# Optimization experiments

Measured on AMD Instinct MI355X. Metric: run time of the kernel, lower is better.

The kernel has to match this reference:

```python
import jax, jax.numpy as jnp
from jax import lax
import numpy as np

D_MODEL = 2048
BATCH = 4
SEQ = 4096
DEPTH = 4

CTX_LEN = 256
GRID_W = 64
EPS = 1e-6
F_MIN = 1e-30
N_MOD = 6

HEAD_DIM = 128
ATTN_HEADS = 8
ATTN_KV_HEADS = 2
ATTN_GROUP = ATTN_HEADS // ATTN_KV_HEADS
ATTN_Q_BLOCK = 128
ROPE_THETA = 10000.0
ATTN_Q_W = ATTN_HEADS * HEAD_DIM
ATTN_KV_W = ATTN_KV_HEADS * HEAD_DIM

HG_HEADS = 4
HG_DK = 128
HG_DV = 128
HG_CHUNK = 16
HG_K_W = HG_HEADS * HG_DK
HG_V_W = HG_HEADS * HG_DV

SG_GROUPS = 4
SG_DIM = 128
SG_CHUNK = 128
SG_W = SG_GROUPS * SG_DIM

D_MIX = ATTN_Q_W + HG_V_W + SG_W
IN_SIZES = (ATTN_Q_W, ATTN_KV_W, ATTN_KV_W, HG_K_W, HG_K_W, HG_K_W, HG_V_W, HG_V_W, SG_W, SG_W)
IN_COLS = 5120

D_FF = 5632
CONV_W = 3


def rms_norm(x, g):
    xf = x.astype(jnp.float32)
    y = xf * lax.rsqrt(jnp.mean(xf * xf, axis=-1, keepdims=True) + EPS)
    return (y * g.astype(jnp.float32)).astype(x.dtype)


def axial_rope_tables(n_tokens):
    rows = n_tokens // GRID_W
    row = jnp.repeat(jnp.arange(rows, dtype=jnp.float32), GRID_W)
    col = jnp.tile(jnp.arange(GRID_W, dtype=jnp.float32), rows)
    n_freq = HEAD_DIM // 4
    inv = ROPE_THETA ** (-jnp.arange(n_freq, dtype=jnp.float32) / n_freq)
    ang = jnp.concatenate([row[:, None] * inv, col[:, None] * inv], axis=-1)
    return jnp.cos(ang), jnp.sin(ang)


def apply_rope(x, cos, sin):
    xf = x.astype(jnp.float32).reshape(*x.shape[:-1], HEAD_DIM // 2, 2)
    x1, x2 = xf[..., 0], xf[..., 1]
    cs, sn = cos[None, :, None, :], sin[None, :, None, :]
    out = jnp.stack([x1 * cs - x2 * sn, x1 * sn + x2 * cs], axis=-1)
    return out.reshape(x.shape).astype(x.dtype)


def gqa_softmax(q, k, v):
    s = jnp.einsum('bqkgd,bskd->bkgqs', q, k).astype(jnp.float32) * (HEAD_DIM ** -0.5)
    p = jax.nn.softmax(s, axis=-1).astype(v.dtype)
    return jnp.einsum('bkgqs,bskd->bqkgd', p, v)


def latent_attention(q, k_all, v_all):
    B, T, H, Dh = q.shape
    nb = T // ATTN_Q_BLOCK
    qb = q.reshape(B, nb, ATTN_Q_BLOCK, ATTN_KV_HEADS, ATTN_GROUP, Dh).transpose(1, 0, 2, 3, 4, 5)
    o = lax.map(lambda qblk: gqa_softmax(qblk, k_all, v_all), qb)
    return o.transpose(1, 0, 2, 3, 4, 5).reshape(B, T, H * Dh)


def context_attention(q, k, v):
    B, L, H, Dh = q.shape
    o = gqa_softmax(q.reshape(B, L, ATTN_KV_HEADS, ATTN_GROUP, Dh), k, v)
    return o.reshape(B, L, H * Dh)


def hgrn_lower_bounds(lb_param):
    p = jax.nn.softmax(lb_param.astype(jnp.float32), axis=1)
    return jnp.cumsum(p, axis=1) - p[:, :1]


def hgrn2_gates(f_raw, lb):
    z = f_raw.astype(jnp.float32)
    lb = lb.reshape(HG_HEADS, HG_DK)
    f = lb + (1.0 - lb) * jax.nn.sigmoid(z)
    log_f = jnp.log(jnp.maximum(f, F_MIN))
    k = (1.0 - lb) * jax.nn.sigmoid(-z)
    return log_f, k


def gla_chunkwise(q, k, v, log_f, s0):
    B, T, H, K = q.shape
    V = v.shape[-1]
    C = HG_CHUNK
    N = T // C
    q, k, log_f = [a.reshape(B, N, C, H, K) for a in (q, k, log_f)]
    v = v.reshape(B, N, C, H, V)
    b = jnp.cumsum(log_f, axis=2)
    tri = jnp.tril(jnp.ones((C, C), dtype=bool))[None, None, :, :, None, None]
    diff = b[:, :, :, None] - b[:, :, None, :]
    decay = jnp.where(tri, jnp.exp(jnp.where(tri, diff, 0.0)), 0.0)
    scores = jnp.einsum('bnthk,bnshk,bntshk->bnhts', q, k, decay)
    o_intra = jnp.einsum('bnhts,bnshv->bnthv', scores, v)
    b_last = b[:, :, -1]
    q_dec = q * jnp.exp(b)
    k_dec = k * jnp.exp(b_last[:, :, None] - b)

    def step(S, xs):
        qd, kd, vv, dl = xs
        o = jnp.einsum('bthk,bhkv->bthv', qd, S)
        S = S * dl[..., None] + jnp.einsum('bthk,bthv->bhkv', kd, vv)
        return S, o

    xs = tuple(jnp.moveaxis(a, 1, 0) for a in (q_dec, k_dec, v, jnp.exp(b_last)))
    s_fin, o_inter = lax.scan(step, s0, xs)
    o = o_intra + jnp.moveaxis(o_inter, 0, 1)
    return o.reshape(B, T, H, V), s_fin


def hgrn2_direction(q_l, i_l, f_l, q_c, i_c, f_c, lb):
    B = q_l.shape[0]
    s0 = jnp.zeros((B, HG_HEADS, HG_DK, HG_DV), jnp.float32)
    logf_c, k_c = hgrn2_gates(f_c, lb)
    o_c, s_ctx = gla_chunkwise(q_c, k_c, i_c, logf_c, s0)
    logf_l, k_l = hgrn2_gates(f_l, lb)
    o_l, _ = gla_chunkwise(q_l, k_l, i_l, logf_l, s_ctx)
    return o_l, o_c


def spatial_gating(u, v, norm_g, w_s, b_s):
    B, T, _ = u.shape
    N = T // SG_CHUNK
    u = jax.nn.gelu(u)
    v = rms_norm(jax.nn.gelu(v).reshape(B, T, SG_GROUPS, SG_DIM), norm_g.reshape(SG_GROUPS, SG_DIM))
    v = v.reshape(B, N, SG_CHUNK, SG_GROUPS, SG_DIM)
    mixed = jnp.einsum('gts,bnsgd->bntgd', w_s, v) + b_s.T[:, :, None]
    return u * mixed.reshape(B, T, SG_W)


def conv_ffn(h, w_up, conv_w, conv_b, w_down):
    T = h.shape[1]
    up = h @ w_up
    pad = jnp.pad(up, ((0, 0), (CONV_W // 2, CONV_W // 2), (0, 0)))
    y = conv_b + sum(pad[:, j:j + T] * conv_w[j] for j in range(CONV_W))
    gate, val = jnp.split(y, 2, axis=-1)
    return (jax.nn.silu(gate) * val) @ w_down


def token_mixers(h, hc, w_in, q_g, k_g, lb_f, lb_b, hg_g, sg_g, sg_w, sg_b, cos, sin, need_ctx):
    B, T, _ = h.shape
    L = hc.shape[1]
    splits = np.cumsum(IN_SIZES)[:-1].tolist()
    (aq, ak, av, hq, hff, hfb, hi, hgt, su, sv) = jnp.split(h @ w_in, splits, axis=-1)
    (aqc, akc, avc, hqc, hffc, hfbc, hic, hgtc, suc, svc) = jnp.split(hc @ w_in, splits, axis=-1)

    q = apply_rope(rms_norm(aq.reshape(B, T, ATTN_HEADS, HEAD_DIM), q_g), cos, sin)
    k = apply_rope(rms_norm(ak.reshape(B, T, ATTN_KV_HEADS, HEAD_DIM), k_g), cos, sin)
    v = av.reshape(B, T, ATTN_KV_HEADS, HEAD_DIM)
    kc = rms_norm(akc.reshape(B, L, ATTN_KV_HEADS, HEAD_DIM), k_g)
    vc = avc.reshape(B, L, ATTN_KV_HEADS, HEAD_DIM)
    attn = latent_attention(q, jnp.concatenate([k, kc], axis=1), jnp.concatenate([v, vc], axis=1))

    def heads(a, d):
        return a.astype(jnp.float32).reshape(a.shape[0], a.shape[1], -1, d)
    flip = lambda a: jnp.flip(a, axis=1)
    q_l, i_l = jax.nn.silu(heads(hq, HG_DK)), heads(hi, HG_DV)
    q_c, i_c = jax.nn.silu(heads(hqc, HG_DK)), heads(hic, HG_DV)
    ff_l, fb_l, ff_c, fb_c = heads(hff, HG_DK), heads(hfb, HG_DK), heads(hffc, HG_DK), heads(hfbc, HG_DK)
    o_f, oc_f = hgrn2_direction(q_l, i_l, ff_l, q_c, i_c, ff_c, lb_f)
    o_b, oc_b = hgrn2_direction(flip(q_l), flip(i_l), flip(fb_l), flip(q_c), flip(i_c), flip(fb_c), lb_b)
    hg_out = (rms_norm(o_f + flip(o_b), hg_g).reshape(B, T, HG_V_W)
              * jax.nn.silu(hgt.astype(jnp.float32))).astype(h.dtype)

    sg = spatial_gating(su, sv, sg_g, sg_w, sg_b)

    mix = jnp.concatenate([attn, hg_out, sg], axis=-1)
    if not need_ctx:
        return mix, None
    qc = rms_norm(aqc.reshape(B, L, ATTN_HEADS, HEAD_DIM), q_g)
    attn_c = context_attention(qc, kc, vc)
    hg_c = (rms_norm(oc_f + flip(oc_b), hg_g).reshape(B, L, HG_V_W)
            * jax.nn.silu(hgtc.astype(jnp.float32))).astype(hc.dtype)
    sg_c = spatial_gating(suc, svc, sg_g, sg_w, sg_b)
    mix_c = jnp.concatenate([attn_c, hg_c, sg_c], axis=-1)
    return mix, mix_c


def setup_inputs(seed: int = 0) -> dict:
    key = jax.random.key(seed)
    ks = jax.random.split(key, 24)
    nrm = lambda k, shape, s: jax.random.normal(k, shape, jnp.float32) * s
    L = DEPTH
    return {
        "x": nrm(ks[0], (BATCH, SEQ, D_MODEL), 1.0),
        "c": nrm(ks[1], (BATCH, D_MODEL), 1.0),
        "ctx": nrm(ks[2], (BATCH, CTX_LEN, D_MODEL), 1.0),
        "c_ctx": nrm(ks[3], (D_MODEL,), 1.0),
        "w_ada": nrm(ks[4], (L, D_MODEL, N_MOD * D_MODEL), 0.5 * D_MODEL ** -0.5),
        "b_ada": nrm(ks[5], (L, N_MOD * D_MODEL), 0.02),
        "norm1_g": 1.0 + nrm(ks[6], (L, D_MODEL), 0.02),
        "w_in": nrm(ks[7], (L, D_MODEL, IN_COLS), D_MODEL ** -0.5),
        "q_norm_g": 1.0 + nrm(ks[8], (L, HEAD_DIM), 0.02),
        "k_norm_g": 1.0 + nrm(ks[9], (L, HEAD_DIM), 0.02),
        "hg_lower_bounds": nrm(ks[10], (2, L, HG_K_W), 0.1),
        "hg_norm_g": 1.0 + nrm(ks[11], (L, HG_DV), 0.02),
        "sg_norm_g": 1.0 + nrm(ks[12], (L, SG_W), 0.02),
        "sg_w": nrm(ks[13], (L, SG_GROUPS, SG_CHUNK, SG_CHUNK), SG_CHUNK ** -0.5),
        "sg_b": 1.0 + nrm(ks[14], (L, SG_GROUPS, SG_CHUNK), 0.02),
        "w_out": nrm(ks[15], (L, D_MIX, D_MODEL), D_MIX ** -0.5),
        "norm2_g": 1.0 + nrm(ks[16], (L, D_MODEL), 0.02),
        "w_up": nrm(ks[17], (L, D_MODEL, 2 * D_FF), D_MODEL ** -0.5),
        "conv_w": nrm(ks[18], (L, CONV_W, 2 * D_FF), CONV_W ** -0.5),
        "conv_b": nrm(ks[19], (L, 2 * D_FF), 0.02),
        "w_down": nrm(ks[20], (L, D_FF, D_MODEL), D_FF ** -0.5),
        "final_norm_g": 1.0 + nrm(ks[21], (D_MODEL,), 0.02),
    }


def reference(x, c, ctx, c_ctx, w_ada, b_ada, norm1_g, w_in, q_norm_g, k_norm_g,
              hg_lower_bounds, hg_norm_g, sg_norm_g, sg_w, sg_b, w_out,
              norm2_g, w_up, conv_w, conv_b, w_down, final_norm_g):
    B, T, _ = x.shape
    cos, sin = axial_rope_tables(T)
    lbs = hgrn_lower_bounds(hg_lower_bounds)
    silu_c = jax.nn.silu(c)
    silu_cc = jax.nn.silu(c_ctx)
    cx = ctx
    for l in range(DEPTH):
        need_ctx = l < DEPTH - 1
        mod = (silu_c @ w_ada[l] + b_ada[l]).reshape(B, N_MOD, 1, D_MODEL)
        mod_c = (silu_cc @ w_ada[l] + b_ada[l]).reshape(N_MOD, D_MODEL)

        h = rms_norm(x, norm1_g[l]) * (1.0 + mod[:, 1]) + mod[:, 0]
        hc = rms_norm(cx, norm1_g[l]) * (1.0 + mod_c[1]) + mod_c[0]
        mix, mix_c = token_mixers(h, hc, w_in[l], q_norm_g[l], k_norm_g[l], lbs[0, l], lbs[1, l],
                                  hg_norm_g[l], sg_norm_g[l], sg_w[l], sg_b[l], cos, sin, need_ctx)
        x = x + mod[:, 2] * (mix @ w_out[l])

        h2 = rms_norm(x, norm2_g[l]) * (1.0 + mod[:, 4]) + mod[:, 3]
        x = x + mod[:, 5] * conv_ffn(h2, w_up[l], conv_w[l], conv_b[l], w_down[l])

        if need_ctx:
            cx = cx + mod_c[2] * (mix_c @ w_out[l])
            hc2 = rms_norm(cx, norm2_g[l]) * (1.0 + mod_c[4]) + mod_c[3]
            cx = cx + mod_c[5] * conv_ffn(hc2, w_up[l], conv_w[l], conv_b[l], w_down[l])
    return rms_norm(x, final_norm_g)
```

## Files before the change

### kernel.hip

```cpp
#include <hip/hip_runtime.h>
#include <cstdio>
#include <cstdint>
#ifndef MK_ONE_LAUNCH
#define MK_ONE_LAUNCH 1
#endif
namespace pg8 {
#define PG8_LAS __attribute__((address_space(3)))
typedef unsigned short bf16_t;
typedef short bf16x8 __attribute__((ext_vector_type(8)));
typedef float f32x4 __attribute__((ext_vector_type(4)));
typedef unsigned u32x4 __attribute__((ext_vector_type(4)));
constexpr int BM = 256, BK = 64, HALF = 128, HTB = HALF * BK * 2  , STAGE_BYTES = 8 * HTB, NXCD = 8, WGM = 8;

__host__ __device__ __forceinline__ int lds_byte(int r, int c) { const int st = (r >> 4) * 2 + (c >> 5), rr = r & 15, cc = c & 31, ob = rr * 64 + cc * 2; return st * 1024 + (ob ^ (((ob >> 9) & 1) << 5)); }
__host__ __device__ __forceinline__ void stage_rc(int b, int& R, int& C) { const int st = b / 1024, sb = b % 1024, swz = sb ^ (((sb >> 9) & 1) << 5); R = (st >> 1) * 16 + swz / 64; C = (st & 1) * 32 + (swz % 64) / 2; }
__host__ __device__ __forceinline__ int perm32(int rho) { const int n = rho >> 4, i = rho & 15; return 8 * (i >> 2) + 4 * n + (i & 3); }

struct Unit { int pm, pn; };
struct Gemm { const bf16_t* A; const bf16_t* Bt; int M, N, K; };

struct StaticOrder {
    int nM, nN, nwg, G, c;
    __host__ __device__ void init(int M, int N, int G_, int c_) { nM = M / BM; nN = N / BM; nwg = nM * nN; G = G_; c = c_; }
    __host__ __device__ bool next(int i, Unit& u) const {
        const long L = (long)i * G + c; if (L >= nwg) return false;
        int wgid = (int)L; { const int q = nwg / NXCD, r = nwg % NXCD, xcd = wgid % NXCD, off = wgid / NXCD; wgid = (xcd < r ? xcd * (q + 1) : r * (q + 1) + (xcd - r) * q) + off; }
        const int nig = WGM * nN, gid = wgid / nig, fm = gid * WGM, gsz = (nM - fm) < WGM ? (nM - fm) : WGM;
        u.pm = fm + ((wgid % nig) % gsz); u.pn = (wgid % nig) / gsz; return true;
    }
    __device__ __forceinline__ void a_ready(const Unit&) const {}
    __device__ __forceinline__ void done(const Unit&) const {}
};

__device__ __forceinline__ unsigned cvt_pk_bf16(float lo, float hi) { unsigned r; asm volatile("v_cvt_pk_bf16_f32 %0, %1, %2" : "=v"(r) : "v"(lo), "v"(hi)); return r; }
typedef float f32x2 __attribute__((ext_vector_type(2)));
__device__ __forceinline__ f32x2 gelu_pk(f32x2 v) {
    const f32x2 av = __builtin_elementwise_abs(v), d = av * 0.2316418882f + 1.0f;
    f32x2 t; t.x = __builtin_amdgcn_rcpf(d.x); t.y = __builtin_amdgcn_rcpf(d.y);
    f32x2 q = t * 0.5307027145f + (-0.7265760135f); q = q * t + 0.7107068705f; q = q * t + (-0.142248368f); q = q * t + 0.127414796f; q = q * t;
    const f32x2 s = (v * v) * (-0.72134752044f);
    f32x2 e; e.x = __builtin_amdgcn_exp2f(s.x); e.y = __builtin_amdgcn_exp2f(s.y);
    const f32x2 m = v * (q * e), r = v - m;
    f32x2 o; o.x = v.x < 0.f ? m.x : r.x; o.y = v.y < 0.f ? m.y : r.y; return o;
}

template <int ACT  > struct EpiBf16 {
    static constexpr bool PERM = true, AFTER_DRAIN = false; static_assert(ACT == 0 || ACT == 1, "EpiBf16: ACT is 0 (none) or 1 (gelu_pk)");
    bf16_t* O; int ldc; const float* bias; int split_cols; size_t split_stride; float scale0;
    __device__ __forceinline__ void operator()(const f32x4 (&acc)[2][2][4][2], const Unit& u, int wr, int wc, int fr, int fq) const {
        const int row0 = u.pm * BM + wr * 64 + fr; int colt = u.pn * BM; bf16_t* base = O;
        float sc = 1.f; if (split_cols) { const int t = colt / split_cols; base += (size_t)t * split_stride; colt -= t * split_cols; if (t == 0) sc = scale0; }
        const int col0 = colt + wc * 32 + 8 * fq, bcol0 = u.pn * BM + wc * 32 + 8 * fq;
        f32x4 bv[2][2];
#pragma unroll
        for (int bj = 0; bj < 2; ++bj)
#pragma unroll
            for (int n = 0; n < 2; ++n) bv[bj][n] = bias ? *(const f32x4*)(bias + bcol0 + bj * HALF + 4 * n) : (f32x4){0.f, 0.f, 0.f, 0.f};
#pragma unroll
        for (int ai = 0; ai < 2; ++ai)
#pragma unroll
            for (int m = 0; m < 4; ++m) { bf16_t* rowp = base + (size_t)(row0 + ai * HALF + m * 16) * ldc + col0;
#pragma unroll
                for (int bj = 0; bj < 2; ++bj) { f32x4 v0 = acc[ai][bj][m][0] + bv[bj][0], v1 = acc[ai][bj][m][1] + bv[bj][1];
                    if (ACT == 1) { f32x2 a = gelu_pk((f32x2){v0[0], v0[1]}), b = gelu_pk((f32x2){v0[2], v0[3]}), c = gelu_pk((f32x2){v1[0], v1[1]}), d = gelu_pk((f32x2){v1[2], v1[3]});
                        v0 = (f32x4){a.x, a.y, b.x, b.y}; v1 = (f32x4){c.x, c.y, d.x, d.y}; }
                    v0 = v0 * sc; v1 = v1 * sc; u32x4 w; w.x = cvt_pk_bf16(v0[0], v0[1]); w.y = cvt_pk_bf16(v0[2], v0[3]); w.z = cvt_pk_bf16(v1[0], v1[1]); w.w = cvt_pk_bf16(v1[2], v1[3]);
                    *(u32x4*)(rowp + bj * HALF) = w; } }
    }
};
template <class Epi, class Sched, bool ALIGN_EPI = false, bool SP2 = false>
__device__ __forceinline__ void gemm_phase(PG8_LAS unsigned char* lds, const Gemm g, const Sched& S, const Epi& E) {
    int tid_l = threadIdx.x; asm volatile("" : "+v"(tid_l)); const int tid = tid_l, wid = __builtin_amdgcn_readfirstlane(tid >> 6), lane = tid & 63, wr = wid >> 2, wc = wid & 3, fr = lane & 15, fq = lane >> 4;
    const int K = g.K, nt = K / BK;
    unsigned voffA[2], voffB[2];
#pragma unroll
    for (int i = 0; i < 2; ++i) { int R, C; stage_rc(tid * 16 + i * 8192, R, C); const int Rb = Epi::PERM ? ((R & ~31) + perm32(R & 31)) : R;
        voffA[i] = (unsigned)(R * K + C) * 2u; voffB[i] = (unsigned)(Rb * K + C) * 2u; }
    const size_t kstep = (size_t)(BK * 2);
    const size_t hstep = (size_t)HALF * K * 2;
    const size_t tstep = 2 * hstep;
    const unsigned ldsw = (unsigned)wid * 1024u;
    const int aoff = lds_byte(wr * 64 + fr, fq * 8), boff = lds_byte(wc * 32 + fr, fq * 8);
#define PG8_SA(b, h) (((b) * 2 + (h)) * HTB)
#define PG8_SB(b, h) ((4 + (b) * 2 + (h)) * HTB)
#define PG8_STAGE(bufoff, gbase, voff) do { _Pragma("unroll") for (int _i = 0; _i < 2; ++_i) \
        __builtin_amdgcn_global_load_lds((const unsigned*)((const char*)(gbase) + (voff)[_i]), (PG8_LAS unsigned*)(lds + (bufoff) + ldsw + _i * 8192), 16, 0, 0); } while (0)
#define PG8_LDA(dst, b, h) do { _Pragma("unroll") for (int m = 0; m < 4; ++m) _Pragma("unroll") for (int k = 0; k < 2; ++k) dst[m][k] = *(const PG8_LAS bf16x8*)(lds + PG8_SA(b, h) + aoff + m * 2048 + k * 1024); } while (0)
#define PG8_LDB(dst, b, h) do { _Pragma("unroll") for (int n = 0; n < 2; ++n) _Pragma("unroll") for (int k = 0; k < 2; ++k) dst[n][k] = *(const PG8_LAS bf16x8*)(lds + PG8_SB(b, h) + boff + n * 2048 + k * 1024); } while (0)
#define PG8_MMA(ai, bj, At, Bt) do { __builtin_amdgcn_s_setprio(1); _Pragma("unroll") for (int m = 0; m < 4; ++m) _Pragma("unroll") for (int n = 0; n < 2; ++n) _Pragma("unroll") for (int k = 0; k < 2; ++k) \
        acc[ai][bj][m][n] = __builtin_amdgcn_mfma_f32_16x16x32_bf16(Bt[n][k], At[m][k], acc[ai][bj][m][n], 0, 0, 0); __builtin_amdgcn_s_setprio(0); } while (0)
#define PG8_WAIT_V(n) asm volatile("s_waitcnt vmcnt(" #n ")" ::: "memory")
#define PG8_WAIT_L(n) asm volatile("s_waitcnt lgkmcnt(" #n ")" ::: "memory")
#define PG8_BAR __builtin_amdgcn_s_barrier()
#define PG8_SCHED __builtin_amdgcn_sched_barrier(0)
    Unit cur, nxt; int ui = 0;
    if (!S.next(0, cur)) return;
    f32x4 acc[2][2][4][2];
#pragma unroll
    for (int a = 0; a < 2; ++a)
#pragma unroll
        for (int b = 0; b < 2; ++b)
#pragma unroll
            for (int m = 0; m < 4; ++m)
#pragma unroll
                for (int n = 0; n < 2; ++n) acc[a][b][m][n] = (f32x4){0.f, 0.f, 0.f, 0.f};
    bf16x8 At[4][2], B0[2][2], B1[2][2];
    const char* cA = (const char*)g.A + (size_t)cur.pm * tstep; const char* cB = (const char*)g.Bt + (size_t)cur.pn * tstep;
    S.a_ready(cur);
    if constexpr (SP2) {
        PG8_STAGE(PG8_SB(0, 0), cB, voffB); PG8_STAGE(PG8_SB(0, 1), cB + hstep, voffB); PG8_STAGE(PG8_SA(0, 0), cA, voffA); PG8_STAGE(PG8_SA(0, 1), cA + hstep, voffA);
        if (wr == 1) PG8_BAR;
        PG8_WAIT_V(2); PG8_BAR;
        PG8_STAGE(PG8_SB(1, 0), cB + kstep, voffB); PG8_STAGE(PG8_SA(1, 0), cA + kstep, voffA); PG8_STAGE(PG8_SB(1, 1), cB + hstep + kstep, voffB);
        PG8_WAIT_V(6); PG8_BAR;
    } else {
        PG8_STAGE(PG8_SB(0, 0), cB, voffB); PG8_STAGE(PG8_SA(0, 0), cA, voffA); PG8_STAGE(PG8_SB(0, 1), cB + hstep, voffB); PG8_STAGE(PG8_SA(0, 1), cA + hstep, voffA);
        if (wr == 1) PG8_BAR;
        PG8_WAIT_V(4); PG8_BAR;
        PG8_STAGE(PG8_SB(1, 0), cB + kstep, voffB); PG8_STAGE(PG8_SA(1, 0), cA + kstep, voffA); PG8_STAGE(PG8_SB(1, 1), cB + hstep + kstep, voffB);
        PG8_WAIT_V(6); PG8_BAR;
    }
    for (;;) {
        const bool has_next = S.next(ui + 1, nxt);
        const char* nA = has_next ? (const char*)g.A + (size_t)nxt.pm * tstep : cA; const char* nB = has_next ? (const char*)g.Bt + (size_t)nxt.pn * tstep : cB;
        for (int t = 0; t < nt; t += 2) {
            const bool last = (t == nt - 2);
            const char* a1 = cA + (size_t)(t + 1) * kstep;
            const char* a2 = last ? nA : cA + (size_t)(t + 2) * kstep; const char* b2 = last ? nB : cB + (size_t)(t + 2) * kstep;
            const char* a3 = a2 + kstep; const char* b3 = b2 + kstep;
            if (last && has_next) S.a_ready(nxt);
            if constexpr (SP2) {
            PG8_LDB(B0, 0, 0); PG8_LDB(B1, 0, 1); PG8_SCHED; PG8_LDA(At, 0, 0); PG8_STAGE(PG8_SA(1, 1), a1 + hstep, voffA);
            PG8_WAIT_V(8); PG8_WAIT_L(0); PG8_BAR; PG8_MMA(0, 0, At, B0); PG8_MMA(0, 1, At, B1); PG8_BAR; PG8_SCHED;
            PG8_LDA(At, 0, 1); PG8_STAGE(PG8_SB(0, 0), b2, voffB); PG8_STAGE(PG8_SB(0, 1), b2 + hstep, voffB); PG8_STAGE(PG8_SA(0, 0), a2, voffA);
            PG8_WAIT_V(8); PG8_WAIT_L(0); PG8_BAR; PG8_MMA(1, 0, At, B0); PG8_MMA(1, 1, At, B1); PG8_BAR; PG8_SCHED;
            PG8_LDB(B0, 1, 0); PG8_LDB(B1, 1, 1); PG8_SCHED; PG8_LDA(At, 1, 0); PG8_STAGE(PG8_SA(0, 1), a2 + hstep, voffA);
            PG8_WAIT_V(8); PG8_WAIT_L(0); PG8_BAR; PG8_MMA(0, 0, At, B0); PG8_MMA(0, 1, At, B1); PG8_BAR; PG8_SCHED;
            PG8_LDA(At, 1, 1); PG8_STAGE(PG8_SB(1, 0), b3, voffB); PG8_STAGE(PG8_SB(1, 1), b3 + hstep, voffB); PG8_STAGE(PG8_SA(1, 0), a3, voffA);
            PG8_WAIT_V(8); PG8_WAIT_L(0); PG8_BAR; PG8_MMA(1, 0, At, B0); PG8_MMA(1, 1, At, B1); PG8_BAR; PG8_SCHED;
            } else {
            PG8_LDB(B0, 0, 0); PG8_SCHED; PG8_LDA(At, 0, 0); PG8_STAGE(PG8_SA(1, 1), a1 + hstep, voffA);
            PG8_WAIT_L(8); PG8_BAR; PG8_WAIT_L(0); PG8_MMA(0, 0, At, B0); PG8_BAR; PG8_SCHED;
            PG8_LDB(B1, 0, 1); PG8_STAGE(PG8_SB(0, 0), b2, voffB);
            PG8_BAR; PG8_WAIT_L(0); PG8_MMA(0, 1, At, B1); PG8_BAR;
            PG8_LDA(At, 0, 1); PG8_STAGE(PG8_SA(0, 0), a2, voffA);
            PG8_BAR; PG8_WAIT_L(0); PG8_MMA(1, 0, At, B0); PG8_BAR; PG8_SCHED;
            PG8_STAGE(PG8_SB(0, 1), b2 + hstep, voffB);
            PG8_WAIT_V(6); PG8_BAR; PG8_MMA(1, 1, At, B1); PG8_BAR;
            PG8_LDB(B0, 1, 0); PG8_SCHED; PG8_LDA(At, 1, 0); PG8_STAGE(PG8_SA(0, 1), a2 + hstep, voffA);
            PG8_WAIT_L(8); PG8_BAR; PG8_WAIT_L(0); PG8_MMA(0, 0, At, B0); PG8_BAR; PG8_SCHED;
            PG8_LDB(B1, 1, 1); PG8_STAGE(PG8_SB(1, 0), b3, voffB);
            PG8_BAR; PG8_WAIT_L(0); PG8_MMA(0, 1, At, B1); PG8_BAR;
            PG8_LDA(At, 1, 1); PG8_STAGE(PG8_SA(1, 0), a3, voffA);
            PG8_BAR; PG8_WAIT_L(0); PG8_MMA(1, 0, At, B0); PG8_BAR; PG8_SCHED;
            PG8_STAGE(PG8_SB(1, 1), b3 + hstep, voffB);
            PG8_WAIT_V(6); PG8_BAR; PG8_MMA(1, 1, At, B1); PG8_BAR;
            }
        }
        if constexpr (ALIGN_EPI) { if (wr == 0) PG8_BAR; }
        if constexpr (!Epi::AFTER_DRAIN) { E(acc, cur, wr, wc, fr, fq); S.done(cur); }
        if (!has_next) break;
#pragma unroll
        for (int a = 0; a < 2; ++a)
#pragma unroll
            for (int b = 0; b < 2; ++b)
#pragma unroll
                for (int m = 0; m < 4; ++m)
#pragma unroll
                    for (int n = 0; n < 2; ++n) acc[a][b][m][n] = (f32x4){0.f, 0.f, 0.f, 0.f};
        cur = nxt; cA = nA; cB = nB; ++ui;
        if constexpr (ALIGN_EPI) { if (wr == 1) PG8_BAR; }
    }
// ... 126 lines not shown
    __syncthreads();
    if (threadIdx.x == 0) {
        unsigned* bar = b.bar;
        __builtin_amdgcn_s_waitcnt(0);
        unsigned nloc = b.st[0], nx = b.st[1];
        if (nloc == 0u) { xcd_barrier_complete(bar, b.x, nloc, nx); b.st[0] = nloc; b.st[1] = nx; }
        const unsigned old = xb_add(&bar[XB_XSUB(b.x)], 1u);
        const unsigned gen = old / nloc;
        if (old + 1u == (gen + 1u) * nloc) {
            __builtin_amdgcn_fence(__ATOMIC_RELEASE, "agent");
            asm volatile("s_waitcnt vmcnt(0)" ::: "memory");
            const unsigned og = xb_add(&bar[XB_TOP], 1u);
            const unsigned tg = og / nx;
            if (og + 1u == (tg + 1u) * nx) xb_add(&bar[XB_TOPGEN], 1u);
            else XB_SPIN(xb_ld(&bar[XB_TOPGEN]) == tg, bar);
            __builtin_amdgcn_fence(__ATOMIC_ACQUIRE, "agent");
            xb_add(&bar[XB_XGEN(b.x)], 1u);
            asm volatile("s_waitcnt vmcnt(0)" ::: "memory");
        } else {
            XB_SPIN(xb_ld(&bar[XB_XGEN(b.x)]) == gen, bar);
            __builtin_amdgcn_fence(__ATOMIC_ACQUIRE, "agent");
            asm volatile("s_waitcnt vmcnt(0)" ::: "memory");
        }
    }
    __syncthreads();
}

struct TileOrder : pg8::StaticOrder {
    bool skip;
    __device__ void init2(int N, int G_, int c_, bool skip_) { skip = skip_; init(skip_ ? NB * SEQ : R, N, G_, c_); }
    __device__ bool next(int i, pg8::Unit& u) const { if (!pg8::StaticOrder::next(i, u)) return false; if (skip) u.pm += u.pm >> 4; return true; }
};
__device__ __forceinline__ unsigned cvt_pk2(float lo, float hi) { return cvtpk_rne(lo, hi); }
template <bool MAKE_H>
struct EpiResGate {
    static constexpr bool PERM = true, AFTER_DRAIN = false;
    float* X; const float* mod_l; int jg; bf16* H; const float* gs; float* rs;
    const float* xin; const float* cin;
    __device__ __forceinline__ void operator()(const pg8::f32x4 (&acc)[2][2][4][2], const pg8::Unit& u, int wr, int wc, int fr, int fq) const {
        const int b = u.pm / 17, jt = u.pm - b * 17, mrow = (jt == 16 ? 4 : b);
        const float* gp = mod_l + (size_t)mrow * NMODC + (size_t)jg * DM;
        const float* gsp = gs + (size_t)mrow * DM;
        const int col0 = u.pn * 256 + wc * 32 + 8 * fq;
        pg8::f32x4 gv[2][2];
#pragma unroll
        for (int bj = 0; bj < 2; ++bj)
#pragma unroll
            for (int n = 0; n < 2; ++n) gv[bj][n] = *(const pg8::f32x4*)(gp + col0 + bj * 128 + 4 * n);
#pragma unroll
        for (int ai = 0; ai < 2; ++ai)
#pragma unroll
            for (int m = 0; m < 4; ++m) { const int row = u.pm * 256 + ai * 128 + wr * 64 + m * 16 + fr; const size_t off = (size_t)row * DM + col0; float ss = 0.f;
                const float* src = xin ? (jt == 16 ? cin + ((size_t)b * CTXL + (row - u.pm * 256)) * DM : xin + ((size_t)b * SEQ + jt * 256 + (row - u.pm * 256)) * DM) + col0 : X + off;
#pragma unroll
                for (int bj = 0; bj < 2; ++bj) { pg8::f32x4 xn[2];
#pragma unroll
                    for (int n = 0; n < 2; ++n) { xn[n] = *(const pg8::f32x4*)(src + bj * 128 + 4 * n) + gv[bj][n] * acc[ai][bj][m][n]; *(pg8::f32x4*)(X + off + bj * 128 + 4 * n) = xn[n]; }
                    if (MAKE_H) {
#pragma unroll
                        for (int n = 0; n < 2; ++n) ss += (xn[n][0] * xn[n][0] + xn[n][1] * xn[n][1]) + (xn[n][2] * xn[n][2] + xn[n][3] * xn[n][3]);
                        const pg8::f32x4 h0 = xn[0] * *(const pg8::f32x4*)(gsp + col0 + bj * 128), h1 = xn[1] * *(const pg8::f32x4*)(gsp + col0 + bj * 128 + 4);
                        v4u w; w.x = cvt_pk2(h0[0], h0[1]); w.y = cvt_pk2(h0[2], h0[3]); w.z = cvt_pk2(h1[0], h1[1]); w.w = cvt_pk2(h1[2], h1[3]);
                        *(v4u*)(H + off + bj * 128) = w; } }
                if (MAKE_H) { ss += __shfl_xor(ss, 16); ss += __shfl_xor(ss, 32); if (fq == 0) unsafeAtomicAdd(rs + row, ss); }
                if (m & 1) asm volatile("" ::: "memory"); }
    }
};
struct EpiBf16N {
    static constexpr bool PERM = true, AFTER_DRAIN = false;
    bf16* O; int ldc; const float* rs; const float* sw;
    __device__ __forceinline__ void operator()(const pg8::f32x4 (&acc)[2][2][4][2], const pg8::Unit& u, int wr, int wc, int fr, int fq) const {
        const int b = u.pm / 17, jt = u.pm - b * 17, mrow = (jt == 16 ? 4 : b);
        const int row0 = u.pm * 256 + wr * 64 + fr, col0 = u.pn * 256 + wc * 32 + 8 * fq;
        const float* swp = sw + (size_t)mrow * ldc + col0;
        pg8::f32x4 bv[2][2];
#pragma unroll
        for (int bj = 0; bj < 2; ++bj)
#pragma unroll
            for (int n = 0; n < 2; ++n) bv[bj][n] = *(const pg8::f32x4*)(swp + bj * 128 + 4 * n);
#pragma unroll
        for (int ai = 0; ai < 2; ++ai)
#pragma unroll
            for (int m = 0; m < 4; ++m) { const int row = row0 + ai * 128 + m * 16; const float rstd = 1.0f / sqrtf(rs[row] * (1.f / DM) + EPS);
                bf16* rowp = O + (size_t)row * ldc + col0;
#pragma unroll
                for (int bj = 0; bj < 2; ++bj) { const pg8::f32x4 v0 = acc[ai][bj][m][0] * rstd + bv[bj][0], v1 = acc[ai][bj][m][1] * rstd + bv[bj][1];
                    pg8::u32x4 w; w.x = cvt_pk2(v0[0], v0[1]); w.y = cvt_pk2(v0[2], v0[3]); w.z = cvt_pk2(v1[0], v1[1]); w.w = cvt_pk2(v1[2], v1[3]);
                    *(pg8::u32x4*)(rowp + bj * 128) = w; } }
    }
};

namespace att {
using bf16x8 = __attribute__((ext_vector_type(8))) short;
using s16x4  = __attribute__((ext_vector_type(4))) short;
using f32x16 = __attribute__((ext_vector_type(16))) float;
using u32x4  = __attribute__((ext_vector_type(4))) unsigned;
constexpr int   D = 128, NW = 8, QBLK = 32, KVBLK = 64;
constexpr float SCALE = 0.088388347648318440f;
constexpr float THR = 8.f;
constexpr int LDQ = 1024, LDK = 256, LDV = INC, LDO = DM;
constexpr size_t SHM_V = KVBLK * D * 2, SHM_K = KVBLK * D * 2, SHM_ATTN = 2 * SHM_V + 2 * SHM_K + NW * 64 * 4;
#define KSWZ(row, colB) ((row) * 256 + ((colB) ^ (((row) & 7) << 4)))
#define SBAR() __builtin_amdgcn_sched_barrier(0)
__device__ __forceinline__ int crow(int r, int hi) { return (r & 3) + 8 * (r >> 2) + 4 * hi; }
__device__ __forceinline__ unsigned cvtpk(float lo, float hi) { unsigned r; asm volatile("v_cvt_pk_bf16_f32 %0, %1, %2" : "=v"(r) : "v"(lo), "v"(hi)); return r; }
__device__ __forceinline__ void partialSM(f32x16& p0, f32x16& p1, float& m_reg, float& mn, float& alpha) {
  constexpr float C = SCALE * 1.4426950408889634f;
  float pmax = p0[0]; for (int r = 1; r < 16; ++r) pmax = fmaxf(pmax, p0[r]); for (int r = 0; r < 16; ++r) pmax = fmaxf(pmax, p1[r]);
  { auto rr = __builtin_amdgcn_permlane32_swap(__float_as_uint(pmax), __float_as_uint(pmax), false, false);
    pmax = fmaxf(__uint_as_float(rr[0]), __uint_as_float(rr[1])); }
  if (__builtin_expect(__all(pmax - m_reg <= THR / SCALE), 1)) { mn = m_reg; alpha = 1.f; }
  else { mn = fmaxf(m_reg, pmax); alpha = __builtin_amdgcn_exp2f((m_reg - mn) * C); m_reg = mn; }
  float mnC = -mn * C;
  for (int r = 0; r < 16; ++r) p0[r] = fmaf(p0[r], C, mnC); for (int r = 0; r < 16; ++r) p1[r] = fmaf(p1[r], C, mnC);
  for (int r = 0; r < 16; ++r) p0[r] = __builtin_amdgcn_exp2f(p0[r]);
}
__device__ __forceinline__ void finishSM(f32x16& p0, f32x16& p1, float alpha, float& l_reg, bf16x8& pa0, bf16x8& pa1, bf16x8& pa2, bf16x8& pa3) {
  for (int r = 0; r < 16; ++r) p1[r] = __builtin_amdgcn_exp2f(p1[r]);
  float ps = 0; for (int r = 0; r < 16; ++r) ps += p0[r]; for (int r = 0; r < 16; ++r) ps += p1[r];
  { auto rr = __builtin_amdgcn_permlane32_swap(__float_as_uint(ps), __float_as_uint(ps), false, false);
    ps = __uint_as_float(rr[0]) + __uint_as_float(rr[1]); }
  l_reg = l_reg * alpha + ps;
// ... 608 lines not shown
            pg8::Gemm g{(const bf16*)(ws + WS_H), (const bf16*)(WB + W_IN), R, INC, DM}; TileOrder S; S.init2(INC, G, bx, false);
            EpiBf16N E{(bf16*)(ws + WS_PROJ), INC, RSL(2 * l), (const float*)(ws + WS_SWIN) + (size_t)l * 5 * INC};
            pg8::gemm_phase<EpiBf16N, TileOrder, true, true>(ldsp, g, S, E);
            GRID_BAR();
        }
        if (IN(pb + 1)) { PH_BEGIN
            const bf16* PROJ = (const bf16*)(ws + WS_PROJ);
            qknorm_phase(PROJ, (bf16*)(ws + WS_QN), (bf16*)(ws + WS_KN), KIN(I_QG) + l * 128, KIN(I_KG) + l * 128, (const float*)(ws + WS_MISC + 16384), (const float*)(ws + WS_MISC + 24576), gw, NGW, lane);
            {   const int nch = last ? 32 : 34, nU = NB * nch * 4;
                for (int u = bx; u < nU; u += G) { const int g = u & 3, bn = u >> 2, b = bn / nch, n = bn - b * nch;
                    sg_unit(b, n, g, l, PROJ, (bf16*)(ws + WS_MIX), KIN(I_SGG) + l * 512, KIN(I_SGW), KIN(I_SGB), ldsp, tid, lane, wave); } }
            hgrn_pre(l, PROJ, (const float*)(ws + WS_MISC), ws + WS_QF, ws + WS_KF, ws + WS_VF, ws + WS_PF, (float*)(ws + WS_DF), (float*)(ws + WS_HS), (float*)(ws + WS_HD), ldsp, bx, G, tid, lane, wave);
            GRID_BAR();
        }
        if (IN(pb + 2)) { PH_BEGIN
            hgrn_scan((float*)(ws + WS_HS), (const float*)(ws + WS_HD), gtid, NT);
            const int nU = last ? 512 : 544;
            for (int u = bx; u < nU; u += G) {
                int b, hq, row_q, row_k, seq;
                if (u < 512) { const int xcd = u & 7, idx = u >> 3; b = xcd >> 1; hq = (xcd & 1) * 4 + (idx >> 4); row_k = b * TB; row_q = row_k + (idx & 15) * 256; seq = TB; }
                else { const int uc = u - 512; b = uc >> 3; hq = uc & 7; row_k = b * TB + SEQ; row_q = row_k; seq = CTXL; }
                const int kvh = hq >> 2;
                att::attn_dense_body((const bf16*)(ws + WS_QN) + (size_t)row_q * 1024 + hq * 128, (const bf16*)(ws + WS_KN) + (size_t)row_k * 256 + kvh * 128,
                                     (const bf16*)(ws + WS_PROJ) + (size_t)row_k * INC + C_AV + kvh * 128, (bf16*)(ws + WS_MIX) + (size_t)row_q * DM + hq * 128, seq, (char*)lds);
            }
            GRID_BAR();
        }
        if (IN(pb + 3)) { PH_BEGIN
            for (int u = bx; u < 32 * NSC; u += G) hgrn_unit2<true>(u & 31, u >> 5, ws + WS_QF, ws + WS_KF, ws + WS_VF, ws + WS_PF, (const float*)(ws + WS_DF), (float*)(ws + WS_HS), (float*)(ws + WS_HD), (bf16*)(ws + WS_HO), ldsp, tid, lane, wave);
            GRID_BAR();
        }
        if (IN(pb + 4)) { PH_BEGIN hg_combine((const bf16*)(ws + WS_HO), (const bf16*)(ws + WS_PROJ), (bf16*)(ws + WS_MIX), KIN(I_HGG) + l * 128, last, gw, NGW, lane); GRID_BAR(); }
        if (IN(pb + 5)) { PH_BEGIN
            pg8::Gemm g{(const bf16*)(ws + WS_MIX), (const bf16*)(WB + W_OUT), R, DM, DM}; TileOrder S; S.init2(DM, G, bx, last);
            EpiResGate<true> E{(float*)(ws + WS_X), MODL, 2, (bf16*)(ws + WS_H), GSL(l, 1), RSL(2 * l + 1), l == 0 ? KIN(I_X) : nullptr, l == 0 ? KIN(I_CTX) : nullptr};
            pg8::gemm_phase<EpiResGate<true>, TileOrder, true, true>(ldsp, g, S, E);
            if (!last) {
                const int nfull = (G == 256) ? 32 : 0; LAS float* scr = (LAS float*)(ldsp + wave * 16384);
                if (bx >= nfull) for (int it = (bx - nfull) * NWAVES + wave; it < convert_count<1 | 2>(); it += (G - nfull) * NWAVES) convert_item<1 | 2>(l + 1, it, kp, ws, scr, lane);
            }
            GRID_BAR();
        }
        if (IN(pb + 6)) { PH_BEGIN
            pg8::Gemm g{(const bf16*)(ws + WS_H), (const bf16*)(WB + W_UP), R, UPC, DM}; TileOrder S; S.init2(UPC, G, bx, last);
            EpiBf16N E{(bf16*)(ws + WS_UP), UPC, RSL(2 * l + 1), (const float*)(ws + WS_SWUP) + (size_t)l * 5 * UPC};
            pg8::gemm_phase<EpiBf16N, TileOrder, true, true>(ldsp, g, S, E);
            GRID_BAR();
        }
        if (IN(pb + 7)) { PH_BEGIN conv_act_phase((const bf16*)(ws + WS_UP), (bf16*)(ws + WS_ACT), KIN(I_CW) + (size_t)l * 3 * UPC, KIN(I_CB) + (size_t)l * UPC, last, gtid, NT); GRID_BAR(); }
        if (IN(pb + 8)) { PH_BEGIN
            pg8::Gemm g{(const bf16*)(ws + WS_ACT), (const bf16*)(WB + W_DN), R, DM, DFF}; TileOrder S; S.init2(DM, G, bx, last);
            if (!last) { EpiResGate<true> E{(float*)(ws + WS_X), MODL, 5, (bf16*)(ws + WS_H), GSL(l + 1, 0), RSL(2 * l + 2), nullptr, nullptr};
                pg8::gemm_phase<EpiResGate<true>, TileOrder, true, true>(ldsp, g, S, E);
                const int nfull = (G == 256) ? 32 : 0; LAS float* scr = (LAS float*)(ldsp + wave * 16384);
                if (bx >= nfull) for (int it = (bx - nfull) * NWAVES + wave; it < convert_count<4 | 8>(); it += (G - nfull) * NWAVES) convert_item<4 | 8>(l + 1, it, kp, ws, scr, lane); }
            else { EpiResGate<false> E{(float*)(ws + WS_X), MODL, 5, nullptr, nullptr, nullptr, nullptr, nullptr};
                pg8::gemm_phase<EpiResGate<false>, TileOrder, true, true>(ldsp, g, S, E); }
            GRID_BAR();
        }
    }
    if (IN(NPHASE - 1)) { PH_BEGIN
        const float* g = KIN(I_FNG); const float* X = (const float*)(ws + WS_X); float* out = KOUT();
        for (int m0 = 2 * gw; m0 < NB * SEQ; m0 += 2 * NGW) {
            v4f v[2][8];
#pragma unroll
            for (int rr = 0; rr < 2; ++rr) { const int m = m0 + rr, b = m >> 12, t = m & 4095; const v4f* xr = (const v4f*)(X + (size_t)(b * TB + t) * DM) + lane;
#pragma unroll
                for (int j = 0; j < 8; ++j) v[rr][j] = xr[64 * j]; }
#pragma unroll
            for (int rr = 0; rr < 2; ++rr) { float ss = 0.f;
#pragma unroll
                for (int j = 0; j < 8; ++j) ss += (v[rr][j].x * v[rr][j].x + v[rr][j].y * v[rr][j].y) + (v[rr][j].z * v[rr][j].z + v[rr][j].w * v[rr][j].w);
                const float rstd = __builtin_amdgcn_rsqf(wave_sum(ss) * (1.f / DM) + EPS);
                v4f* orow = (v4f*)(out + (size_t)(m0 + rr) * DM) + lane;
#pragma unroll
                for (int j = 0; j < 8; ++j) orow[64 * j] = v[rr][j] * rstd * *(const v4f*)(g + 4 * lane + 256 * j); }
        }
    }
#undef IN
}

extern "C" void kernel_launch(void* const* d_in, const int* in_sizes, int n_in, void* d_out, int out_size, void* d_ws, size_t ws_size, hipStream_t stream) {
    static int grid = 0;
    if (grid == 0) {
        if (n_in != 22 || in_sizes[0] != NB * SEQ * DM || out_size != NB * SEQ * DM || ws_size < WS_END) {
            fprintf(stderr, "kernel_launch: unexpected shapes (n_in %d in0 %d out %d ws %zu, need ws >= %zu); nothing launched\n", n_in, n_in > 0 ? in_sizes[0] : -1, out_size, ws_size, (size_t)WS_END); grid = -1; return; }
        int dev = 0, cus = 0, per_cu = 0;
        if (hipGetDevice(&dev) != hipSuccess || hipDeviceGetAttribute(&cus, hipDeviceAttributeMultiprocessorCount, dev) != hipSuccess) { grid = -1; return; }
        if (hipFuncSetAttribute((const void*)mk_fwd, hipFuncAttributeMaxDynamicSharedMemorySize, LDS_BYTES) != hipSuccess) { fprintf(stderr, "kernel_launch: hipFuncSetAttribute failed\n"); grid = -1; return; }
// ... 20 lines not shown
```

Measured before the change: 9.430 ms.

## Split context-row tiles of residual GEMMs into half-N units across more workgroups

The out-projection and down-projection GEMMs now run only the latent-row tiles through the normal tile order. The context-row tiles (one per batch) are redistributed as half-width (128-column) units over up to 64 workgroups via a new CtxHalfOrder scheduler, with a HALF_N mode in the GEMM loop and the residual-gate epilogue that skips the second B half. The weight-conversion work is shifted to the remaining workgroups. The aim is to balance the tail of these phases and give the overlapped conversion work more blocks, at the cost of an extra block-level sync and smaller, less efficient tiles for the context rows.

```diff
diff --git a/kernel.hip b/kernel.hip
--- a/kernel.hip
+++ b/kernel.hip
@@ -16,7 +16,7 @@
 __host__ __device__ __forceinline__ void stage_rc(int b, int& R, int& C) { const int st = b / 1024, sb = b % 1024, swz = sb ^ (((sb >> 9) & 1) << 5); R = (st >> 1) * 16 + swz / 64; C = (st & 1) * 32 + (swz % 64) / 2; }
 __host__ __device__ __forceinline__ int perm32(int rho) { const int n = rho >> 4, i = rho & 15; return 8 * (i >> 2) + 4 * n + (i & 3); }
 
-struct Unit { int pm, pn; };
+struct Unit { int pm, pn, hn; };
 struct Gemm { const bf16_t* A; const bf16_t* Bt; int M, N, K; };
 
 struct StaticOrder {
@@ -26,7 +26,7 @@
         const long L = (long)i * G + c; if (L >= nwg) return false;
         int wgid = (int)L; { const int q = nwg / NXCD, r = nwg % NXCD, xcd = wgid % NXCD, off = wgid / NXCD; wgid = (xcd < r ? xcd * (q + 1) : r * (q + 1) + (xcd - r) * q) + off; }
         const int nig = WGM * nN, gid = wgid / nig, fm = gid * WGM, gsz = (nM - fm) < WGM ? (nM - fm) : WGM;
-        u.pm = fm + ((wgid % nig) % gsz); u.pn = (wgid % nig) / gsz; return true;
+        u.pm = fm + ((wgid % nig) % gsz); u.pn = (wgid % nig) / gsz; u.hn = 0; return true;
     }
     __device__ __forceinline__ void a_ready(const Unit&) const {}
     __device__ __forceinline__ void done(const Unit&) const {}
@@ -45,7 +45,7 @@
 }
 
 template <int ACT  > struct EpiBf16 {
-    static constexpr bool PERM = true, AFTER_DRAIN = false; static_assert(ACT == 0 || ACT == 1, "EpiBf16: ACT is 0 (none) or 1 (gelu_pk)");
+    static constexpr bool PERM = true, AFTER_DRAIN = false, HALF_N = false; static_assert(ACT == 0 || ACT == 1, "EpiBf16: ACT is 0 (none) or 1 (gelu_pk)");
     bf16_t* O; int ldc; const float* bias; int split_cols; size_t split_stride; float scale0;
     __device__ __forceinline__ void operator()(const f32x4 (&acc)[2][2][4][2], const Unit& u, int wr, int wc, int fr, int fq) const {
         const int row0 = u.pm * BM + wr * 64 + fr; int colt = u.pn * BM; bf16_t* base = O;
@@ -71,6 +71,7 @@
 template <class Epi, class Sched, bool ALIGN_EPI = false, bool SP2 = false>
 __device__ __forceinline__ void gemm_phase(PG8_LAS unsigned char* lds, const Gemm g, const Sched& S, const Epi& E) {
     int tid_l = threadIdx.x; asm volatile("" : "+v"(tid_l)); const int tid = tid_l, wid = __builtin_amdgcn_readfirstlane(tid >> 6), lane = tid & 63, wr = wid >> 2, wc = wid & 3, fr = lane & 15, fq = lane >> 4;
+    static_assert(!Epi::HALF_N || SP2, "HALF_N units exist for the two-super-phase loop only");
     const int K = g.K, nt = K / BK;
     unsigned voffA[2], voffB[2];
 #pragma unroll
@@ -105,7 +106,7 @@
 #pragma unroll
                 for (int n = 0; n < 2; ++n) acc[a][b][m][n] = (f32x4){0.f, 0.f, 0.f, 0.f};
     bf16x8 At[4][2], B0[2][2], B1[2][2];
-    const char* cA = (const char*)g.A + (size_t)cur.pm * tstep; const char* cB = (const char*)g.Bt + (size_t)cur.pn * tstep;
+    const char* cA = (const char*)g.A + (size_t)cur.pm * tstep; const char* cB = (const char*)g.Bt + (size_t)cur.pn * tstep + (Epi::HALF_N ? (size_t)cur.hn * hstep : (size_t)0);
     S.a_ready(cur);
     if constexpr (SP2) {
         PG8_STAGE(PG8_SB(0, 0), cB, voffB); PG8_STAGE(PG8_SB(0, 1), cB + hstep, voffB); PG8_STAGE(PG8_SA(0, 0), cA, voffA); PG8_STAGE(PG8_SA(0, 1), cA + hstep, voffA);
@@ -122,7 +123,7 @@
     }
     for (;;) {
         const bool has_next = S.next(ui + 1, nxt);
-        const char* nA = has_next ? (const char*)g.A + (size_t)nxt.pm * tstep : cA; const char* nB = has_next ? (const char*)g.Bt + (size_t)nxt.pn * tstep : cB;
+        const char* nA = has_next ? (const char*)g.A + (size_t)nxt.pm * tstep : cA; const char* nB = has_next ? (const char*)g.Bt + (size_t)nxt.pn * tstep + (Epi::HALF_N ? (size_t)nxt.hn * hstep : (size_t)0) : cB;
         for (int t = 0; t < nt; t += 2) {
             const bool last = (t == nt - 2);
             const char* a1 = cA + (size_t)(t + 1) * kstep;
@@ -130,14 +131,14 @@
             const char* a3 = a2 + kstep; const char* b3 = b2 + kstep;
             if (last && has_next) S.a_ready(nxt);
             if constexpr (SP2) {
-            PG8_LDB(B0, 0, 0); PG8_LDB(B1, 0, 1); PG8_SCHED; PG8_LDA(At, 0, 0); PG8_STAGE(PG8_SA(1, 1), a1 + hstep, voffA);
-            PG8_WAIT_V(8); PG8_WAIT_L(0); PG8_BAR; PG8_MMA(0, 0, At, B0); PG8_MMA(0, 1, At, B1); PG8_BAR; PG8_SCHED;
+            PG8_LDB(B0, 0, 0); if constexpr (!Epi::HALF_N) PG8_LDB(B1, 0, 1); PG8_SCHED; PG8_LDA(At, 0, 0); PG8_STAGE(PG8_SA(1, 1), a1 + hstep, voffA);
+            PG8_WAIT_V(8); PG8_WAIT_L(0); PG8_BAR; PG8_MMA(0, 0, At, B0); if constexpr (!Epi::HALF_N) PG8_MMA(0, 1, At, B1); PG8_BAR; PG8_SCHED;
             PG8_LDA(At, 0, 1); PG8_STAGE(PG8_SB(0, 0), b2, voffB); PG8_STAGE(PG8_SB(0, 1), b2 + hstep, voffB); PG8_STAGE(PG8_SA(0, 0), a2, voffA);
-            PG8_WAIT_V(8); PG8_WAIT_L(0); PG8_BAR; PG8_MMA(1, 0, At, B0); PG8_MMA(1, 1, At, B1); PG8_BAR; PG8_SCHED;
-            PG8_LDB(B0, 1, 0); PG8_LDB(B1, 1, 1); PG8_SCHED; PG8_LDA(At, 1, 0); PG8_STAGE(PG8_SA(0, 1), a2 + hstep, voffA);
-            PG8_WAIT_V(8); PG8_WAIT_L(0); PG8_BAR; PG8_MMA(0, 0, At, B0); PG8_MMA(0, 1, At, B1); PG8_BAR; PG8_SCHED;
+            PG8_WAIT_V(8); PG8_WAIT_L(0); PG8_BAR; PG8_MMA(1, 0, At, B0); if constexpr (!Epi::HALF_N) PG8_MMA(1, 1, At, B1); PG8_BAR; PG8_SCHED;
+            PG8_LDB(B0, 1, 0); if constexpr (!Epi::HALF_N) PG8_LDB(B1, 1, 1); PG8_SCHED; PG8_LDA(At, 1, 0); PG8_STAGE(PG8_SA(0, 1), a2 + hstep, voffA);
+            PG8_WAIT_V(8); PG8_WAIT_L(0); PG8_BAR; PG8_MMA(0, 0, At, B0); if constexpr (!Epi::HALF_N) PG8_MMA(0, 1, At, B1); PG8_BAR; PG8_SCHED;
             PG8_LDA(At, 1, 1); PG8_STAGE(PG8_SB(1, 0), b3, voffB); PG8_STAGE(PG8_SB(1, 1), b3 + hstep, voffB); PG8_STAGE(PG8_SA(1, 0), a3, voffA);
-            PG8_WAIT_V(8); PG8_WAIT_L(0); PG8_BAR; PG8_MMA(1, 0, At, B0); PG8_MMA(1, 1, At, B1); PG8_BAR; PG8_SCHED;
+            PG8_WAIT_V(8); PG8_WAIT_L(0); PG8_BAR; PG8_MMA(1, 0, At, B0); if constexpr (!Epi::HALF_N) PG8_MMA(1, 1, At, B1); PG8_BAR; PG8_SCHED;
             } else {
             PG8_LDB(B0, 0, 0); PG8_SCHED; PG8_LDA(At, 0, 0); PG8_STAGE(PG8_SA(1, 1), a1 + hstep, voffA);
             PG8_WAIT_L(8); PG8_BAR; PG8_WAIT_L(0); PG8_MMA(0, 0, At, B0); PG8_BAR; PG8_SCHED;
@@ -330,19 +331,20 @@
     __device__ bool next(int i, pg8::Unit& u) const { if (!pg8::StaticOrder::next(i, u)) return false; if (skip) u.pm += u.pm >> 4; return true; }
 };
 __device__ __forceinline__ unsigned cvt_pk2(float lo, float hi) { return cvtpk_rne(lo, hi); }
-template <bool MAKE_H>
+template <bool MAKE_H, bool HALF = false>
 struct EpiResGate {
-    static constexpr bool PERM = true, AFTER_DRAIN = false;
+    static constexpr bool PERM = true, AFTER_DRAIN = false, HALF_N = HALF;
     float* X; const float* mod_l; int jg; bf16* H; const float* gs; float* rs;
     const float* xin; const float* cin;
     __device__ __forceinline__ void operator()(const pg8::f32x4 (&acc)[2][2][4][2], const pg8::Unit& u, int wr, int wc, int fr, int fq) const {
         const int b = u.pm / 17, jt = u.pm - b * 17, mrow = (jt == 16 ? 4 : b);
         const float* gp = mod_l + (size_t)mrow * NMODC + (size_t)jg * DM;
         const float* gsp = gs + (size_t)mrow * DM;
-        const int col0 = u.pn * 256 + wc * 32 + 8 * fq;
+        const int col0 = u.pn * 256 + (HALF ? u.hn * 128 : 0) + wc * 32 + 8 * fq;
+        constexpr int NBJ = HALF ? 1 : 2;
         pg8::f32x4 gv[2][2];
 #pragma unroll
-        for (int bj = 0; bj < 2; ++bj)
+        for (int bj = 0; bj < NBJ; ++bj)
 #pragma unroll
             for (int n = 0; n < 2; ++n) gv[bj][n] = *(const pg8::f32x4*)(gp + col0 + bj * 128 + 4 * n);
 #pragma unroll
@@ -351,7 +353,7 @@
             for (int m = 0; m < 4; ++m) { const int row = u.pm * 256 + ai * 128 + wr * 64 + m * 16 + fr; const size_t off = (size_t)row * DM + col0; float ss = 0.f;
                 const float* src = xin ? (jt == 16 ? cin + ((size_t)b * CTXL + (row - u.pm * 256)) * DM : xin + ((size_t)b * SEQ + jt * 256 + (row - u.pm * 256)) * DM) + col0 : X + off;
 #pragma unroll
-                for (int bj = 0; bj < 2; ++bj) { pg8::f32x4 xn[2];
+                for (int bj = 0; bj < NBJ; ++bj) { pg8::f32x4 xn[2];
 #pragma unroll
                     for (int n = 0; n < 2; ++n) { xn[n] = *(const pg8::f32x4*)(src + bj * 128 + 4 * n) + gv[bj][n] * acc[ai][bj][m][n]; *(pg8::f32x4*)(X + off + bj * 128 + 4 * n) = xn[n]; }
                     if (MAKE_H) {
@@ -365,7 +367,7 @@
     }
 };
 struct EpiBf16N {
-    static constexpr bool PERM = true, AFTER_DRAIN = false;
+    static constexpr bool PERM = true, AFTER_DRAIN = false, HALF_N = false;
     bf16* O; int ldc; const float* rs; const float* sw;
     __device__ __forceinline__ void operator()(const pg8::f32x4 (&acc)[2][2][4][2], const pg8::Unit& u, int wr, int wc, int fr, int fq) const {
         const int b = u.pm / 17, jt = u.pm - b * 17, mrow = (jt == 16 ? 4 : b);
@@ -386,6 +388,13 @@
                     pg8::u32x4 w; w.x = cvt_pk2(v0[0], v0[1]); w.y = cvt_pk2(v0[2], v0[3]); w.z = cvt_pk2(v1[0], v1[1]); w.w = cvt_pk2(v1[2], v1[3]);
                     *(pg8::u32x4*)(rowp + bj * 128) = w; } }
     }
+};
+
+struct CtxHalfOrder {
+    int nN, G, c;
+    __device__ bool next(int i, pg8::Unit& u) const { const int L = i * G + c; if (c >= G || L >= NB * nN * 2) return false; u.hn = L & 1; u.pn = (L >> 1) % nN; u.pm = ((L >> 1) / nN) * 17 + 16; return true; }
+    __device__ __forceinline__ void a_ready(const pg8::Unit&) const {}
+    __device__ __forceinline__ void done(const pg8::Unit&) const {}
 };
 
 namespace att {
@@ -1060,11 +1069,17 @@
         }
         if (IN(pb + 4)) { PH_BEGIN hg_combine((const bf16*)(ws + WS_HO), (const bf16*)(ws + WS_PROJ), (bf16*)(ws + WS_MIX), KIN(I_HGG) + l * 128, last, gw, NGW, lane); GRID_BAR(); }
         if (IN(pb + 5)) { PH_BEGIN
-            pg8::Gemm g{(const bf16*)(ws + WS_MIX), (const bf16*)(WB + W_OUT), R, DM, DM}; TileOrder S; S.init2(DM, G, bx, last);
-            EpiResGate<true> E{(float*)(ws + WS_X), MODL, 2, (bf16*)(ws + WS_H), GSL(l, 1), RSL(2 * l + 1), l == 0 ? KIN(I_X) : nullptr, l == 0 ? KIN(I_CTX) : nullptr};
-            pg8::gemm_phase<EpiResGate<true>, TileOrder, true, true>(ldsp, g, S, E);
+            pg8::Gemm g{(const bf16*)(ws + WS_MIX), (const bf16*)(WB + W_OUT), R, DM, DM};
+            {   TileOrder S; S.init2(DM, G, bx, true);
+                EpiResGate<true> E{(float*)(ws + WS_X), MODL, 2, (bf16*)(ws + WS_H), GSL(l, 1), RSL(2 * l + 1), l == 0 ? KIN(I_X) : nullptr, l == 0 ? KIN(I_CTX) : nullptr};
+                pg8::gemm_phase<EpiResGate<true>, TileOrder, true, true>(ldsp, g, S, E); }
             if (!last) {
-                const int nfull = (G == 256) ? 32 : 0; LAS float* scr = (LAS float*)(ldsp + wave * 16384);
+                const int nh = (G >= 64) ? 64 : G;
+                __syncthreads();
+                if (bx < nh) { CtxHalfOrder S{DM / 256, nh, bx};
+                    EpiResGate<true, true> E{(float*)(ws + WS_X), MODL, 2, (bf16*)(ws + WS_H), GSL(l, 1), RSL(2 * l + 1), l == 0 ? KIN(I_X) : nullptr, l == 0 ? KIN(I_CTX) : nullptr};
+                    pg8::gemm_phase<EpiResGate<true, true>, CtxHalfOrder, true, true>(ldsp, g, S, E); }
+                const int nfull = (G > 64) ? 64 : 0; LAS float* scr = (LAS float*)(ldsp + wave * 16384);
                 if (bx >= nfull) for (int it = (bx - nfull) * NWAVES + wave; it < convert_count<1 | 2>(); it += (G - nfull) * NWAVES) convert_item<1 | 2>(l + 1, it, kp, ws, scr, lane);
             }
             GRID_BAR();
@@ -1077,12 +1092,18 @@
         }
         if (IN(pb + 7)) { PH_BEGIN conv_act_phase((const bf16*)(ws + WS_UP), (bf16*)(ws + WS_ACT), KIN(I_CW) + (size_t)l * 3 * UPC, KIN(I_CB) + (size_t)l * UPC, last, gtid, NT); GRID_BAR(); }
         if (IN(pb + 8)) { PH_BEGIN
-            pg8::Gemm g{(const bf16*)(ws + WS_ACT), (const bf16*)(WB + W_DN), R, DM, DFF}; TileOrder S; S.init2(DM, G, bx, last);
-            if (!last) { EpiResGate<true> E{(float*)(ws + WS_X), MODL, 5, (bf16*)(ws + WS_H), GSL(l + 1, 0), RSL(2 * l + 2), nullptr, nullptr};
-                pg8::gemm_phase<EpiResGate<true>, TileOrder, true, true>(ldsp, g, S, E);
-                const int nfull = (G == 256) ? 32 : 0; LAS float* scr = (LAS float*)(ldsp + wave * 16384);
-                if (bx >= nfull) for (int it = (bx - nfull) * NWAVES + wave; it < convert_count<4 | 8>(); it += (G - nfull) * NWAVES) convert_item<4 | 8>(l + 1, it, kp, ws, scr, lane); }
-            else { EpiResGate<false> E{(float*)(ws + WS_X), MODL, 5, nullptr, nullptr, nullptr, nullptr, nullptr};
+            pg8::Gemm g{(const bf16*)(ws + WS_ACT), (const bf16*)(WB + W_DN), R, DM, DFF}; TileOrder S; S.init2(DM, G, bx, true);
+            if (!last) {
+                {   EpiResGate<true> E{(float*)(ws + WS_X), MODL, 5, (bf16*)(ws + WS_H), GSL(l + 1, 0), RSL(2 * l + 2), nullptr, nullptr};
+                    pg8::gemm_phase<EpiResGate<true>, TileOrder, true, true>(ldsp, g, S, E); }
+                const int nh = (G >= 64) ? 64 : G;
+                __syncthreads();
+                if (bx < nh) { CtxHalfOrder S2{DM / 256, nh, bx};
+                    EpiResGate<true, true> E2{(float*)(ws + WS_X), MODL, 5, (bf16*)(ws + WS_H), GSL(l + 1, 0), RSL(2 * l + 2), nullptr, nullptr};
+                    pg8::gemm_phase<EpiResGate<true, true>, CtxHalfOrder, true, true>(ldsp, g, S2, E2); }
+                const int nfull = (G > 64) ? 64 : 0; LAS float* scr = (LAS float*)(ldsp + wave * 16384);
+                if (bx >= nfull) for (int it = (bx - nfull) * NWAVES + wave; it < convert_count<4 | 8>(); it += (G - nfull) * NWAVES) convert_item<4 | 8>(l + 1, it, kp, ws, scr, lane);
+            } else { EpiResGate<false> E{(float*)(ws + WS_X), MODL, 5, nullptr, nullptr, nullptr, nullptr, nullptr};
                 pg8::gemm_phase<EpiResGate<false>, TileOrder, true, true>(ldsp, g, S, E); }
             GRID_BAR();
         }
```

After: 9.406 ms. About the same (-0.3%).
